# Kernel tuning notes

Measured on AMD Instinct MI355X. Metric: run time of the kernel, lower is better.

The kernel has to match this reference:

```python
"""Hybrid streaming-encoder residual block (1 layer).

Parallel token mixers on one RMS-normalised input, merged by per-channel sigmoid gates:
  A: chunked gMLP spatial gating. u * (W_s v + b) over blocks of 128 positions, with a
     chunk-causal (64-frame chunk) lower-block-triangular W_s per channel group.
  B: Griffin recurrent branch. Width-4 causal depthwise conv, then RG-LRU, times a GELU gate.
Then a dense SwiGLU channel mixer and a Gemma-3n style gated per-layer input embedding.
Every sub-layer uses sandwich RMSNorm.

Inputs:  x (BATCH, SEQ, D_MODEL), p (DEPTH, BATCH, SEQ, 256), per-layer weights stacked on DEPTH.
Output:  (BATCH, SEQ, D_MODEL)
"""
import jax, jax.numpy as jnp
from jax import lax

D_MODEL = 1024
BATCH = 8
SEQ = 8192
DEPTH = 1

CHUNK = 64
GMLP_BLOCK = 128
GMLP_WIDTH = D_MODEL
GMLP_GROUPS = 8
GMLP_GROUP_DIM = GMLP_WIDTH // GMLP_GROUPS
LRU_WIDTH = D_MODEL
LRU_HEADS = 16
LRU_HEAD_DIM = LRU_WIDTH // LRU_HEADS
CONV_WIDTH = 4
LRU_C = 8.0
D_FF = ((-(-8 * D_MODEL // 3) + 255) // 256) * 256
PLE_DIM = 256
EPS = 1e-6
SPLITS = (GMLP_WIDTH, 2 * GMLP_WIDTH, 2 * GMLP_WIDTH + LRU_WIDTH,
          2 * GMLP_WIDTH + 2 * LRU_WIDTH, 2 * GMLP_WIDTH + 2 * LRU_WIDTH + D_MODEL)
IN_COLS = 2 * GMLP_WIDTH + 2 * LRU_WIDTH + 2 * D_MODEL


def rms_norm(x, g):
    xf = x.astype(jnp.float32)
    y = xf * lax.rsqrt(jnp.mean(xf * xf, axis=-1, keepdims=True) + EPS)
    return (y * g.astype(jnp.float32)).astype(x.dtype)


def layer_norm(x, g, b):
    xf = x.astype(jnp.float32)
    mu = jnp.mean(xf, axis=-1, keepdims=True)
    var = jnp.mean(jnp.square(xf - mu), axis=-1, keepdims=True)
    y = (xf - mu) * lax.rsqrt(var + EPS)
    return (y * g.astype(jnp.float32) + b.astype(jnp.float32)).astype(x.dtype)


def gmlp_spatial_gate(u, v, ln_g, ln_b, w_s, b_s):
    bsz, seq, _ = v.shape
    n_blk = seq // GMLP_BLOCK
    v = layer_norm(v, ln_g, ln_b)
    vb = v.reshape(bsz, n_blk, GMLP_BLOCK, GMLP_GROUPS, GMLP_GROUP_DIM)
    chunk_id = jnp.arange(GMLP_BLOCK) // CHUNK
    mask = chunk_id[None, :] <= chunk_id[:, None]
    w = jnp.where(mask[None], w_s, jnp.zeros_like(w_s))
    mixed = jnp.einsum('gij,bnjgc->bnigc', w, vb) + b_s.T[None, None, :, :, None]
    return u * mixed.reshape(bsz, seq, GMLP_WIDTH)


def causal_depthwise_conv(x, w, b):
    c = x.shape[-1]
    y = lax.conv_general_dilated(
        x, w[:, None, :].astype(x.dtype), window_strides=(1,),
        padding=[(CONV_WIDTH - 1, 0)],
        dimension_numbers=('NWC', 'WIO', 'NWC'), feature_group_count=c)
    return y + b


def block_diag_linear(x, w, b):
    bsz, seq, _ = x.shape
    xh = x.reshape(bsz, seq, LRU_HEADS, LRU_HEAD_DIM)
    y = jnp.einsum('bshi,hij->bshj', xh, w).reshape(bsz, seq, LRU_WIDTH)
    return y + b


def rg_lru(x, w_r, b_r, w_i, b_i, lam):
    r = jax.nn.sigmoid(block_diag_linear(x, w_r, b_r).astype(jnp.float32))
    i = jax.nn.sigmoid(block_diag_linear(x, w_i, b_i).astype(jnp.float32))
    log_a = -LRU_C * r * jax.nn.softplus(-lam.astype(jnp.float32))
    a = jnp.exp(log_a)
    gated_x = jnp.sqrt(-jnp.expm1(2.0 * log_a)) * (i * x.astype(jnp.float32))

    def combine(left, right):
        a1, h1 = left
        a2, h2 = right
        return a1 * a2, a2 * h1 + h2

    _, h = lax.associative_scan(combine, (a, gated_x), axis=1)
    return h.astype(x.dtype)


def setup_inputs(seed: int = 0) -> dict:
    key = jax.random.key(seed)
    ks = iter(jax.random.split(key, 40))

    def nrm(shape, fan_in):
        return jax.random.normal(next(ks), shape, jnp.float32) * (fan_in ** -0.5)

    def gain(shape):
        return 1.0 + 0.05 * jax.random.normal(next(ks), shape, jnp.float32)

    def bias(shape, scale=0.02):
        return scale * jax.random.normal(next(ks), shape, jnp.float32)

    L = DEPTH
    x = jax.random.normal(next(ks), (BATCH, SEQ, D_MODEL), jnp.float32)
    p = jax.random.normal(next(ks), (L, BATCH, SEQ, PLE_DIM), jnp.float32)
    a0 = jax.random.uniform(next(ks), (L, LRU_WIDTH), jnp.float32, minval=0.9, maxval=0.999)
    s = a0 ** (1.0 / LRU_C)
    lru_lambda = jnp.log(s) - jnp.log1p(-s)
    return {
        "x": x,
        "p": p,
        "norm_mix_pre": gain((L, D_MODEL)),
        "norm_mix_post": gain((L, D_MODEL)),
        "w_in": nrm((L, D_MODEL, IN_COLS), D_MODEL),
        "gmlp_ln_g": gain((L, GMLP_WIDTH)),
        "gmlp_ln_b": bias((L, GMLP_WIDTH)),
        "gmlp_w_s": nrm((L, GMLP_GROUPS, GMLP_BLOCK, GMLP_BLOCK), GMLP_BLOCK),
        "gmlp_b_s": 1.0 + 0.1 * jax.random.normal(next(ks), (L, GMLP_GROUPS, GMLP_BLOCK), jnp.float32),
        "conv_w": nrm((L, CONV_WIDTH, LRU_WIDTH), CONV_WIDTH),
        "conv_b": bias((L, LRU_WIDTH)),
        "lru_w_r": nrm((L, LRU_HEADS, LRU_HEAD_DIM, LRU_HEAD_DIM), LRU_HEAD_DIM),
        "lru_b_r": bias((L, LRU_WIDTH)),
        "lru_w_i": nrm((L, LRU_HEADS, LRU_HEAD_DIM, LRU_HEAD_DIM), LRU_HEAD_DIM),
        "lru_b_i": bias((L, LRU_WIDTH)),
        "lru_lambda": lru_lambda,
        "w_branch_a": nrm((L, GMLP_WIDTH, D_MODEL), GMLP_WIDTH),
        "w_branch_b": nrm((L, LRU_WIDTH, D_MODEL), LRU_WIDTH),
        "w_out": nrm((L, D_MODEL, D_MODEL), D_MODEL),
        "norm_ffn_pre": gain((L, D_MODEL)),
        "norm_ffn_post": gain((L, D_MODEL)),
        "ffn_w_gate": nrm((L, D_MODEL, D_FF), D_MODEL),
        "ffn_w_up": nrm((L, D_MODEL, D_FF), D_MODEL),
        "ffn_w_down": nrm((L, D_FF, D_MODEL), D_FF),
        "norm_ple_pre": gain((L, D_MODEL)),
        "norm_ple_post": gain((L, D_MODEL)),
        "ple_w_in": nrm((L, PLE_DIM, D_MODEL), PLE_DIM),
        "ple_w_gate": nrm((L, D_MODEL, D_MODEL), D_MODEL),
    }


def reference(x, p, norm_mix_pre, norm_mix_post, w_in, gmlp_ln_g, gmlp_ln_b, gmlp_w_s,
              gmlp_b_s, conv_w, conv_b, lru_w_r, lru_b_r, lru_w_i, lru_b_i, lru_lambda,
              w_branch_a, w_branch_b, w_out, norm_ffn_pre, norm_ffn_post, ffn_w_gate,
              ffn_w_up, ffn_w_down, norm_ple_pre, norm_ple_post, ple_w_in, ple_w_gate):
    for l in range(DEPTH):
        h = rms_norm(x, norm_mix_pre[l])
        z = h @ w_in[l]
        u, v, xr, yr, ga, gb = jnp.split(z, SPLITS, axis=-1)
        a_out = gmlp_spatial_gate(jax.nn.gelu(u), jax.nn.gelu(v), gmlp_ln_g[l], gmlp_ln_b[l],
                                  gmlp_w_s[l], gmlp_b_s[l])
        xr = causal_depthwise_conv(xr, conv_w[l], conv_b[l])
        b_out = rg_lru(xr, lru_w_r[l], lru_b_r[l], lru_w_i[l], lru_b_i[l], lru_lambda[l]) * jax.nn.gelu(yr)
        merged = jax.nn.sigmoid(ga) * (a_out @ w_branch_a[l]) + jax.nn.sigmoid(gb) * (b_out @ w_branch_b[l])
        x = x + rms_norm(merged @ w_out[l], norm_mix_post[l])
        h = rms_norm(x, norm_ffn_pre[l])
        f = (jax.nn.silu(h @ ffn_w_gate[l]) * (h @ ffn_w_up[l])) @ ffn_w_down[l]
        x = x + rms_norm(f, norm_ffn_post[l])
        gate = jax.nn.sigmoid(rms_norm(x, norm_ple_pre[l]) @ ple_w_gate[l])
        e = p[l] @ ple_w_in[l]
        x = x + rms_norm(gate * e, norm_ple_post[l])
    return x
```

## Files before the change

kernel.hip:

```cpp
#include <hip/hip_runtime.h>
#include <hip/hip_cooperative_groups.h>
#include <cstdio>
#include <cstdint>
namespace cg = cooperative_groups;
#ifndef REP_MASK
#define REP_MASK 0
#endif
#ifndef MK_ONE
#define MK_ONE 1
#endif
namespace pg8 {
#define PG8_LAS __attribute__((address_space(3)))
typedef unsigned short bf16_t;
typedef short bf16x8 __attribute__((ext_vector_type(8)));
typedef float f32x4 __attribute__((ext_vector_type(4)));
typedef unsigned u32x4 __attribute__((ext_vector_type(4)));
constexpr int BM = 256, BK = 64, HALF = 128, HTB = HALF * BK * 2  , STAGE_BYTES = 8 * HTB, NXCD = 8, WGM = 8;

__host__ __device__ __forceinline__ int lds_byte(int r, int c) { const int st = (r >> 4) * 2 + (c >> 5), rr = r & 15, cc = c & 31, ob = rr * 64 + cc * 2; return st * 1024 + (ob ^ (((ob >> 9) & 1) << 5)); }
__host__ __device__ __forceinline__ void stage_rc(int b, int& R, int& C) { const int st = b / 1024, sb = b % 1024, swz = sb ^ (((sb >> 9) & 1) << 5); R = (st >> 1) * 16 + swz / 64; C = (st & 1) * 32 + (swz % 64) / 2; }
__host__ __device__ __forceinline__ int perm32(int rho) { const int n = rho >> 4, i = rho & 15; return 8 * (i >> 2) + 4 * n + (i & 3); }

struct Unit { int pm, pn; };
struct Gemm { const bf16_t* A; const bf16_t* Bt; int M, N, K, lda; };
// ... 175 lines not shown
            } else if (mode == 2) {
#pragma unroll
                for (int e = 0; e < 4; ++e) { v0[e] = fsigmoid(v0[e]); v1[e] = fsigmoid(v1[e]); }
            }
            *(u32x4*)(Zs + row * ZLD + (col & 1023)) = pack8(v0, v1);
        EPI_LOOP_END
    }
};
struct EpiPlain {
    static constexpr bool PERM = true, AFTER_DRAIN = false; bf16_t* O; int ldc;
    __device__ __forceinline__ void operator()(const f32x4 (&acc)[2][2][4][2], const Unit& u, int wr, int wc, int fr, int fq) const {
        EPI_LOOP_BEGIN
            *(u32x4*)(O + row * ldc + col) = pack8(v0, v1);
        EPI_LOOP_END
    }
};
__device__ __forceinline__ void mul8(f32x4& v0, f32x4& v1, const u32x4 w) { v0[0] *= bf_lo(w.x); v0[1] *= bf_hi(w.x); v0[2] *= bf_lo(w.y); v0[3] *= bf_hi(w.y); v1[0] *= bf_lo(w.z); v1[1] *= bf_hi(w.z); v1[2] *= bf_lo(w.w); v1[3] *= bf_hi(w.w); }
__device__ __forceinline__ void add8(f32x4& v0, f32x4& v1, const u32x4 w) { v0[0] += bf_lo(w.x); v0[1] += bf_hi(w.x); v0[2] += bf_lo(w.y); v0[3] += bf_hi(w.y); v1[0] += bf_lo(w.z); v1[1] += bf_hi(w.z); v1[2] += bf_lo(w.w); v1[3] += bf_hi(w.w); }
template <bool ADD> struct EpiGate {
    static constexpr bool PERM = true, AFTER_DRAIN = false; bf16_t* O; const bf16_t* G; int ld;
    __device__ __forceinline__ void operator()(const f32x4 (&acc)[2][2][4][2], const Unit& u, int wr, int wc, int fr, int fq) const {
        const int row0 = u.pm * 256 + wr * 64 + fr, col0 = u.pn * 256 + wc * 32 + 8 * fq;
#pragma unroll
        for (int ai = 0; ai < 2; ++ai) {
            u32x4 gw[4][2], ow[4][2];
#pragma unroll
            for (int m = 0; m < 4; ++m)
#pragma unroll
                for (int bj = 0; bj < 2; ++bj) { const size_t off = (size_t)(row0 + ai * 128 + m * 16) * ld + col0 + bj * 128; gw[m][bj] = *(const u32x4*)(G + off); if (ADD) ow[m][bj] = *(const u32x4*)(O + off); }
#pragma unroll
            for (int m = 0; m < 4; ++m)
#pragma unroll
                for (int bj = 0; bj < 2; ++bj) { const size_t off = (size_t)(row0 + ai * 128 + m * 16) * ld + col0 + bj * 128; f32x4 v0 = acc[ai][bj][m][0], v1 = acc[ai][bj][m][1];
                    mul8(v0, v1, gw[m][bj]); if (ADD) add8(v0, v1, ow[m][bj]);
                    *(u32x4*)(O + off) = pack8(v0, v1); }
        }
    }
};
struct EpiSwiglu {
    static constexpr bool PERM = true, AFTER_DRAIN = false; bf16_t* O;
    __device__ __forceinline__ void operator()(const f32x4 (&acc)[2][2][4][2], const Unit& u, int wr, int wc, int fr, int fq) const {
        EPI_LOOP_BEGIN
            const int hid = u.pn * 128 + bj * 64 + wc * 16 + 4 * fq; (void)col;
            f32x4 o;
#pragma unroll
            for (int e = 0; e < 4; ++e) o[e] = v0[e] * fsigmoid(v0[e]) * v1[e];
            u32x2 w; w.x = cvt_pk_bf16(o[0], o[1]); w.y = cvt_pk_bf16(o[2], o[3]);
            *(u32x2*)(O + row * DFF + hid) = w;
        EPI_LOOP_END
    }
};
struct EpiSigMul {
    static constexpr bool PERM = true, AFTER_DRAIN = false; bf16_t* O;
    __device__ __forceinline__ void operator()(const f32x4 (&acc)[2][2][4][2], const Unit& u, int wr, int wc, int fr, int fq) const {
        const int row0 = u.pm * 256 + wr * 64 + fr, col0 = u.pn * 256 + wc * 32 + 8 * fq;
#pragma unroll
        for (int ai = 0; ai < 2; ++ai) {
            u32x4 ow[4][2];
#pragma unroll
            for (int m = 0; m < 4; ++m)
#pragma unroll
                for (int bj = 0; bj < 2; ++bj) ow[m][bj] = *(const u32x4*)(O + (size_t)(row0 + ai * 128 + m * 16) * DM + col0 + bj * 128);
#pragma unroll
            for (int m = 0; m < 4; ++m)
#pragma unroll
                for (int bj = 0; bj < 2; ++bj) { f32x4 v0 = acc[ai][bj][m][0], v1 = acc[ai][bj][m][1];
#pragma unroll
                    for (int e = 0; e < 4; ++e) { v0[e] = fsigmoid(v0[e]); v1[e] = fsigmoid(v1[e]); }
                    mul8(v0, v1, ow[m][bj]);
                    *(u32x4*)(O + (size_t)(row0 + ai * 128 + m * 16) * DM + col0 + bj * 128) = pack8(v0, v1); }
        }
    }
};

struct PanelOrder {
    int nN, pm;
    __device__ void init(int N, int pm_) { nN = N / 256; pm = pm_; }
    __device__ bool next(int i, Unit& u) const { if (i >= nN) return false; u.pm = pm; u.pn = i; return true; }
    __device__ __forceinline__ void a_ready(const Unit&) const {}
    __device__ __forceinline__ void done(const Unit&) const {}
};
template <int MODE> __device__ __forceinline__ void transpose_item(const float* W, int K, int N, bf16_t* WT, LAS float* scr, int item, int lane) {
    const int nblk = N / 32, kb = item / nblk, nb = item % nblk, k0 = 64 * kb, n0 = 32 * nb;
    float tv[32];
#pragma unroll
    for (int i = 0; i < 32; ++i) tv[i] = W[(size_t)(k0 + 2 * i + (lane >> 5)) * N + n0 + (lane & 31)];
#pragma unroll
    for (int i = 0; i < 32; ++i) scr[(2 * i + (lane >> 5)) * 33 + (lane & 31)] = tv[i];
    asm volatile("s_waitcnt lgkmcnt(0)" ::: "memory");
    const int c = lane & 7;
#pragma unroll
    for (int j = 0; j < 4; ++j) { const int n = (lane >> 3) + 8 * j; const LAS float* s = scr + (8 * c) * 33 + n;
        u32x4 o; o.x = cvt_pk_bf16(s[0 * 33], s[1 * 33]); o.y = cvt_pk_bf16(s[2 * 33], s[3 * 33]); o.z = cvt_pk_bf16(s[4 * 33], s[5 * 33]); o.w = cvt_pk_bf16(s[6 * 33], s[7 * 33]);
        const int ng = n0 + n; const int drow = (MODE == 0) ? ng : (256 * (ng >> 7) + 8 * ((ng & 127) >> 2) + (ng & 3) + 4 * (MODE - 1));
        *(u32x4*)(WT + (size_t)drow * K + k0 + 8 * c) = o; }
    asm volatile("s_waitcnt lgkmcnt(0)" ::: "memory");
}

struct Args { const float* in[28]; float* out; unsigned char* ws; int ph_lo, ph_hi; };

__device__ __forceinline__ void prologue(const __attribute__((address_space(4))) Args* ap, LAS unsigned char* lds, int gw, int NGW, int wave, int lane) {
    Args a;
    for (int i = 0; i < 28; ++i) a.in[i] = ap->in[i];
    a.out = ap->out; a.ws = ap->ws;
    unsigned char* ws = a.ws;
    LAS float* scr = (LAS float*)(lds + wave * 16384);
    constexpr int I_IN = 16 * (NIN / 32), I_SQ = 16 * 32, I_GU = 16 * (DFF / 32), I_DN = (DFF / 64) * 32, I_PI = 4 * 32;
    constexpr int NITEMS = I_IN + 4 * I_SQ + 2 * I_GU + I_DN + I_PI;
    for (int it = gw; it < NITEMS; it += NGW) {
        int r = it;
        if (r < I_IN) { transpose_item<0>(a.in[4], DM, NIN, (bf16_t*)(ws + WS_WIN), scr, r, lane); continue; } r -= I_IN;
        if (r < I_SQ) { transpose_item<0>(a.in[16], DM, DM, (bf16_t*)(ws + WS_WA), scr, r, lane); continue; } r -= I_SQ;
        if (r < I_SQ) { transpose_item<0>(a.in[17], DM, DM, (bf16_t*)(ws + WS_WB), scr, r, lane); continue; } r -= I_SQ;
        if (r < I_SQ) { transpose_item<0>(a.in[18], DM, DM, (bf16_t*)(ws + WS_WO), scr, r, lane); continue; } r -= I_SQ;
        if (r < I_SQ) { transpose_item<0>(a.in[27], DM, DM, (bf16_t*)(ws + WS_WPG), scr, r, lane); continue; } r -= I_SQ;
        if (r < I_GU) { transpose_item<1>(a.in[21], DM, DFF, (bf16_t*)(ws + WS_WGU), scr, r, lane); continue; } r -= I_GU;
        if (r < I_GU) { transpose_item<2>(a.in[22], DM, DFF, (bf16_t*)(ws + WS_WGU), scr, r, lane); continue; } r -= I_GU;
        if (r < I_DN) { transpose_item<0>(a.in[23], DFF, DM, (bf16_t*)(ws + WS_WDN), scr, r, lane); continue; } r -= I_DN;
        transpose_item<0>(a.in[26], PLE, DM, (bf16_t*)(ws + WS_WPIN), scr, r, lane);
    }
    const int gt = gw * 64 + lane, NGT = NGW * 64;
    { const float* wsrc = a.in[7]; bf16_t* d = (bf16_t*)(ws + WS_WSB);
      for (int e = gt; e < 8 * 128 * 128; e += NGT) { const int i = (e >> 7) & 127, j = e & 127; d[e] = ((j >> 6) <= (i >> 6)) ? f2bf(wsrc[e]) : (bf16_t)0; } }
    { bf16_t* d = (bf16_t*)(ws + WS_LRT); const float* cw = a.in[9];
      for (int e = gt; e < 2 * 16 * 4 * 64 * 64; e += NGT) { const int c = e & 63, j = (e >> 6) & 63, k = (e >> 12) & 3, hd = (e >> 14) & 15, which = e >> 18;
          const float* src = which ? a.in[13] : a.in[11]; d[e] = f2bf(cw[k * DM + hd * 64 + c] * src[hd * 4096 + c * 64 + j]); } }
    { float* d = (float*)(ws + WS_BIASP); const float* cb = a.in[10];
      for (int e = gw; e < 2 * DM; e += NGW) { const int which = e >> 10, ch = e & 1023, hd = ch >> 6, j = ch & 63; const float* w = (which ? a.in[13] : a.in[11]) + hd * 4096 + j;
          const float part = wave_sum(cb[hd * 64 + lane] * w[lane * 64]);
          if (lane == 0) d[e] = (which ? a.in[14] : a.in[12])[ch] + part; }
      for (int e = gt; e < DM; e += NGT) d[2 * DM + e] = 8.0f * 1.4426950408889634f * log1pf(expf(-a.in[15][e])); }
    { const f32x4* src = (const f32x4*)a.in[1]; u32x2* d = (u32x2*)(ws + WS_PB);
      for (int e = gt; e < M * PLE / 4; e += 4 * NGT) { f32x4 v[4];
#pragma unroll
          for (int i = 0; i < 4; ++i) v[i] = src[e + i * NGT < M * PLE / 4 ? e + i * NGT : e];
#pragma unroll
          for (int i = 0; i < 4; ++i) if (e + i * NGT < M * PLE / 4) { u32x2 w; w.x = cvt_pk_bf16(v[i][0], v[i][1]); w.y = cvt_pk_bf16(v[i][2], v[i][3]); d[e + i * NGT] = w; } } }
    { const float* x = a.in[0]; const float* g = a.in[2]; bf16_t* H = (bf16_t*)(ws + WS_H);
      f32x4 nx[4], gq[4];
#pragma unroll
      for (int j = 0; j < 4; ++j) { gq[j] = *(const f32x4*)(g + 256 * j + 4 * lane); nx[j] = *(const f32x4*)(x + (size_t)gw * DM + 256 * j + 4 * lane); }
      for (int m = gw; m < M; m += NGW) {
          f32x4 v[4]; float ss = 0.f;
#pragma unroll
          for (int j = 0; j < 4; ++j) { v[j] = nx[j]; ss += (v[j][0] * v[j][0] + v[j][1] * v[j][1]) + (v[j][2] * v[j][2] + v[j][3] * v[j][3]); }
          { const int mn = m + NGW < M ? m + NGW : m;
#pragma unroll
              for (int j = 0; j < 4; ++j) nx[j] = *(const f32x4*)(x + (size_t)mn * DM + 256 * j + 4 * lane); }
          const float rs = rsqrtf(wave_sum(ss) * (1.f / DM) + EPS);
#pragma unroll
          for (int j = 0; j < 4; ++j) { const f32x4 gg = gq[j]; u32x2 w; w.x = cvt_pk_bf16(v[j][0] * rs * gg[0], v[j][1] * rs * gg[1]); w.y = cvt_pk_bf16(v[j][2] * rs * gg[2], v[j][3] * rs * gg[3]);
              *(u32x2*)(H + (size_t)m * DM + 256 * j + 4 * lane) = w; }
      } }
}

template <bool XIN_BF16, bool XOUT_BF16>
__device__ __forceinline__ void norm_pass(const unsigned char* xin, size_t xin_pitch, const bf16_t* y, int ldy, const float* g1, unsigned char* xo, size_t xo_pitch, const float* g2, bf16_t* hn, int wave, int lane) {
    u32x4 yq[2], xb[2]; f32x4 xf[2][2];
    f32x4 G1[2][2], G2[2][2];
#pragma unroll
    for (int j = 0; j < 2; ++j) { const int c0 = 512 * j + 8 * lane; G1[j][0] = *(const f32x4*)(g1 + c0); G1[j][1] = *(const f32x4*)(g1 + c0 + 4);
        if (g2) { G2[j][0] = *(const f32x4*)(g2 + c0); G2[j][1] = *(const f32x4*)(g2 + c0 + 4); } else { G2[j][0] = G1[j][0]; G2[j][1] = G1[j][1]; } }
#define NP_LOAD(r_) do { _Pragma("unroll") for (int j = 0; j < 2; ++j) { const int c0 = 512 * j + 8 * lane; yq[j] = *(const u32x4*)(y + (size_t)(r_) * ldy + c0); \
        if (XIN_BF16) xb[j] = *(const u32x4*)(xin + (size_t)(r_) * xin_pitch + 2 * c0); \
        else { xf[j][0] = *(const f32x4*)(xin + (size_t)(r_) * xin_pitch + 4 * c0); xf[j][1] = *(const f32x4*)(xin + (size_t)(r_) * xin_pitch + 4 * c0 + 16); } } } while (0)
    NP_LOAD(wave);
    for (int r = wave; r < 256; r += NWAVES) {
        float yv[16], xv[16]; float ss = 0.f;
#pragma unroll
        for (int j = 0; j < 2; ++j) { const u32x4 w = yq[j];
            yv[8 * j + 0] = bf_lo(w.x); yv[8 * j + 1] = bf_hi(w.x); yv[8 * j + 2] = bf_lo(w.y); yv[8 * j + 3] = bf_hi(w.y); yv[8 * j + 4] = bf_lo(w.z); yv[8 * j + 5] = bf_hi(w.z); yv[8 * j + 6] = bf_lo(w.w); yv[8 * j + 7] = bf_hi(w.w);
            if (XIN_BF16) { const u32x4 a = xb[j];
                xv[8 * j + 0] = bf_lo(a.x); xv[8 * j + 1] = bf_hi(a.x); xv[8 * j + 2] = bf_lo(a.y); xv[8 * j + 3] = bf_hi(a.y); xv[8 * j + 4] = bf_lo(a.z); xv[8 * j + 5] = bf_hi(a.z); xv[8 * j + 6] = bf_lo(a.w); xv[8 * j + 7] = bf_hi(a.w);
            } else {
#pragma unroll
                for (int e = 0; e < 4; ++e) { xv[8 * j + e] = xf[j][0][e]; xv[8 * j + 4 + e] = xf[j][1][e]; } } }
        NP_LOAD(r + NWAVES < 256 ? r + NWAVES : r);
#pragma unroll
        for (int e = 0; e < 16; ++e) ss += yv[e] * yv[e];
        const float rs = rsqrtf(wave_sum(ss) * (1.f / DM) + EPS);
        float s2 = 0.f;
#pragma unroll
        for (int j = 0; j < 2; ++j) { const int c0 = 512 * j + 8 * lane; const f32x4 ga = G1[j][0], gb = G1[j][1];
#pragma unroll
            for (int e = 0; e < 4; ++e) { xv[8 * j + e] += yv[8 * j + e] * rs * ga[e]; xv[8 * j + 4 + e] += yv[8 * j + 4 + e] * rs * gb[e]; }
            if (XOUT_BF16) { *(u32x4*)(xo + (size_t)r * xo_pitch + 2 * c0) = pack8((f32x4){xv[8 * j], xv[8 * j + 1], xv[8 * j + 2], xv[8 * j + 3]}, (f32x4){xv[8 * j + 4], xv[8 * j + 5], xv[8 * j + 6], xv[8 * j + 7]});
#pragma unroll
                for (int e = 0; e < 8; ++e) xv[8 * j + e] = bf1(f2bf(xv[8 * j + e]));
            } else { *(f32x4*)(xo + (size_t)r * xo_pitch + 4 * c0) = (f32x4){xv[8 * j], xv[8 * j + 1], xv[8 * j + 2], xv[8 * j + 3]};
                *(f32x4*)(xo + (size_t)r * xo_pitch + 4 * c0 + 16) = (f32x4){xv[8 * j + 4], xv[8 * j + 5], xv[8 * j + 6], xv[8 * j + 7]}; } }
        if (hn) {
#pragma unroll
            for (int e = 0; e < 16; ++e) s2 += xv[e] * xv[e];
            const float r2 = rsqrtf(wave_sum(s2) * (1.f / DM) + EPS);
#pragma unroll
            for (int j = 0; j < 2; ++j) { const int c0 = 512 * j + 8 * lane; const f32x4 ga = G2[j][0], gb = G2[j][1];
                f32x4 o0, o1;
#pragma unroll
                for (int e = 0; e < 4; ++e) { o0[e] = xv[8 * j + e] * r2 * ga[e]; o1[e] = xv[8 * j + 4 + e] * r2 * gb[e]; }
                *(u32x4*)(hn + (size_t)r * DM + c0) = pack8(o0, o1); }
        }
    }
#undef NP_LOAD
}
#define LDS_BARRIER() do { asm volatile("s_waitcnt lgkmcnt(0)" ::: "memory"); __builtin_amdgcn_s_barrier(); asm volatile("" ::: "memory"); } while (0)
typedef short s16x4 __attribute__((ext_vector_type(4)));
__device__ __forceinline__ void mixerA_unit(LAS unsigned char* lds, int blk, const bf16_t* Z, bf16_t* AO, const bf16_t* WSB, const float* ln_g, const float* ln_b, const float* b_s) {
    const int tid = threadIdx.x, wave = __builtin_amdgcn_readfirstlane(tid >> 6), lane = tid & 63, fr = lane & 15, fq = lane >> 4;
    LAS float* st = (LAS float*)lds;
    LAS bf16_t* Wl = (LAS bf16_t*)(lds + 1024);
    LAS bf16_t* Vn = Wl + 128 * 136;
    const size_t row0 = (size_t)blk * 128;
    const int cc = tid & 15;
    u32x4 wq[4], vq[4]; f32x4 lg0, lg1, lb0, lb1;
#define MA_PREFETCH(g) do { _Pragma("unroll") for (int it = 0; it < 4; ++it) { const int q = tid + 512 * it; wq[it] = *(const u32x4*)(WSB + (g) * 16384 + (q >> 4) * 128 + (q & 15) * 8); \
        vq[it] = *(const u32x4*)(Z + (row0 + (tid >> 4) + 32 * it) * ZLD + ZSEC + (g) * 128 + cc * 8); } \
        lg0 = *(const f32x4*)(ln_g + (g) * 128 + cc * 8); lg1 = *(const f32x4*)(ln_g + (g) * 128 + cc * 8 + 4); lb0 = *(const f32x4*)(ln_b + (g) * 128 + cc * 8); lb1 = *(const f32x4*)(ln_b + (g) * 128 + cc * 8 + 4); } while (0)
    MA_PREFETCH(0);
#pragma unroll 8
    for (int rr = 0; rr < 16; ++rr) {
        const int r = 16 * wave + rr; const bf16_t* vp = Z + (row0 + r) * ZLD + ZSEC + lane * 16;
        const u32x4 w0 = *(const u32x4*)vp, w1 = *(const u32x4*)(vp + 8);
        float f[16] = {bf_lo(w0.x), bf_hi(w0.x), bf_lo(w0.y), bf_hi(w0.y), bf_lo(w0.z), bf_hi(w0.z), bf_lo(w0.w), bf_hi(w0.w), bf_lo(w1.x), bf_hi(w1.x), bf_lo(w1.y), bf_hi(w1.y), bf_lo(w1.z), bf_hi(w1.z), bf_lo(w1.w), bf_hi(w1.w)};
        float s = 0.f, q = 0.f;
#pragma unroll
        for (int e = 0; e < 16; ++e) { s += f[e]; q += f[e] * f[e]; }
#pragma unroll
        for (int o = 1; o < 64; o <<= 1) { s += __shfl_xor(s, o); q += __shfl_xor(q, o); }
        const float mean = s * (1.f / 1024.f); const float var = fmaxf(q * (1.f / 1024.f) - mean * mean, 0.f);
        if (lane == 0) { st[2 * r] = mean; st[2 * r + 1] = rsqrtf(var + EPS); }
    }
    LDS_BARRIER();
    const unsigned vaddr = (unsigned)(uintptr_t)(Vn + (8 * fq + (fr >> 2)) * 136 + 16 * wave + 4 * (fr & 3));
    for (int g = 0; g < 8; ++g) {
#pragma unroll
        for (int it = 0; it < 4; ++it) { const int q = tid + 512 * it; *(LAS u32x4*)(Wl + (q >> 4) * 136 + (q & 15) * 8) = wq[it]; }
#pragma unroll
        for (int it = 0; it < 4; ++it) { const int j = (tid >> 4) + 32 * it; const u32x4 w = vq[it]; const float mu = st[2 * j], rs = st[2 * j + 1];
            const f32x4 o0 = (f32x4){(bf_lo(w.x) - mu) * rs * lg0[0] + lb0[0], (bf_hi(w.x) - mu) * rs * lg0[1] + lb0[1], (bf_lo(w.y) - mu) * rs * lg0[2] + lb0[2], (bf_hi(w.y) - mu) * rs * lg0[3] + lb0[3]};
            const f32x4 o1 = (f32x4){(bf_lo(w.z) - mu) * rs * lg1[0] + lb1[0], (bf_hi(w.z) - mu) * rs * lg1[1] + lb1[1], (bf_lo(w.w) - mu) * rs * lg1[2] + lb1[2], (bf_hi(w.w) - mu) * rs * lg1[3] + lb1[3]};
            *(LAS u32x4*)(Vn + j * 136 + cc * 8) = pack8(o0, o1); }
        LDS_BARRIER();
        u32x2 uq[8]; float bsv[8];
#pragma unroll
        for (int it = 0; it < 8; ++it) { uq[it] = *(const u32x2*)(Z + (row0 + 16 * it + fr) * ZLD + g * 128 + 16 * wave + 4 * fq); bsv[it] = b_s[g * 128 + 16 * it + fr]; }
        asm volatile("" ::: "memory");
        MA_PREFETCH(g < 7 ? g + 1 : 7);
        s16x4 t00, t01, t10, t11, t20, t21, t30, t31;
        asm volatile("ds_read_b64_tr_b16 %0, %8\n\tds_read_b64_tr_b16 %1, %8 offset:1088\n\tds_read_b64_tr_b16 %2, %8 offset:8704\n\tds_read_b64_tr_b16 %3, %8 offset:9792\n\t"
                     "ds_read_b64_tr_b16 %4, %8 offset:17408\n\tds_read_b64_tr_b16 %5, %8 offset:18496\n\tds_read_b64_tr_b16 %6, %8 offset:26112\n\tds_read_b64_tr_b16 %7, %8 offset:27200\n\ts_waitcnt lgkmcnt(0)"
                     : "=&v"(t00), "=&v"(t01), "=&v"(t10), "=&v"(t11), "=&v"(t20), "=&v"(t21), "=&v"(t30), "=&v"(t31) : "v"(vaddr) : "memory");
        bf16x8 avk[4];
        avk[0] = __builtin_shufflevector(t00, t01, 0, 1, 2, 3, 4, 5, 6, 7); avk[1] = __builtin_shufflevector(t10, t11, 0, 1, 2, 3, 4, 5, 6, 7);
        avk[2] = __builtin_shufflevector(t20, t21, 0, 1, 2, 3, 4, 5, 6, 7); avk[3] = __builtin_shufflevector(t30, t31, 0, 1, 2, 3, 4, 5, 6, 7);
        f32x4 acc[8];
#pragma unroll
        for (int it = 0; it < 8; ++it) acc[it] = (f32x4){0.f, 0.f, 0.f, 0.f};
#pragma unroll
        for (int k = 0; k < 4; ++k) {
#pragma unroll
            for (int it = 0; it < 8; ++it) { if (it < 4 && k >= 2) continue;
                const bf16x8 bv = *(const LAS bf16x8*)(Wl + (16 * it + fr) * 136 + 32 * k + 8 * fq);
                acc[it] = __builtin_amdgcn_mfma_f32_16x16x32_bf16(avk[k], bv, acc[it], 0, 0, 0); } }
#pragma unroll
        for (int it = 0; it < 8; ++it) { const float bs = bsv[it]; const u32x2 uw = uq[it];
            u32x2 o; o.x = cvt_pk_bf16(bf_lo(uw.x) * (acc[it][0] + bs), bf_hi(uw.x) * (acc[it][1] + bs)); o.y = cvt_pk_bf16(bf_lo(uw.y) * (acc[it][2] + bs), bf_hi(uw.y) * (acc[it][3] + bs));
            *(u32x2*)(AO + (row0 + 16 * it + fr) * DM + g * 128 + 16 * wave + 4 * fq) = o; }
        LDS_BARRIER();
    }
#undef MA_PREFETCH
}

typedef float f32x16 __attribute__((ext_vector_type(16)));
__device__ __forceinline__ void mixerB_unit(LAS unsigned char* lds, int unit, const bf16_t* Z, bf16_t* BO, const bf16_t* LRT, const float* BIASP, const float* conv_w, const float* conv_b) {
    const int tid = threadIdx.x, wave = __builtin_amdgcn_readfirstlane(tid >> 6), lane = tid & 63, l31 = lane & 31, hh = lane >> 5;
    const int b = unit >> 5, hd = (unit >> 1) & 15, half = unit & 1, ch0 = hd * 64, jo = half * 32;
    const bool is_c = wave < 4;
    constexpr int NT = SEQ / 128;
    LAS bf16_t* wl = (LAS bf16_t*)lds;
    LAS bf16_t* xrl = (LAS bf16_t*)(lds + 36864);
    LAS float* cwl = (LAS float*)(lds + 74592);
    LAS float* alb = (LAS float*)(lds + 75616);
    LAS float* gil = (LAS float*)(lds + 112480);
    LAS float* sA = (LAS float*)(lds + 130912);
    LAS float* sH = sA + 256;
    LAS float* cry = sH + 256;
#pragma unroll
    for (int it = 0; it < 4; ++it) { const int q = tid + 512 * it, row = q >> 3, c8 = q & 7, gate = row >> 7, k = (row >> 5) & 3, j = row & 31;
        *(LAS u32x4*)(wl + row * 72 + c8 * 8) = *(const u32x4*)(LRT + ((size_t)((gate * 16 + hd) * 4 + k) * 64 + jo + j) * 64 + c8 * 8); }
    if (tid < 128) cwl[tid] = conv_w[(tid >> 5) * DM + ch0 + jo + (tid & 31)];
    else if (tid < 192) { const int wq = (tid - 128) >> 5, ch = ch0 + jo + (tid & 31); cwl[128 + (tid - 128)] = BIASP[wq * DM + ch]; cwl[192 + (tid - 128)] = wq ? conv_b[ch] : BIASP[2 * DM + ch]; }
    if (tid < 64) cry[tid] = 0.f;
    const int sid = tid & 255, sc = sid & 31, seg = sid >> 5;
    const bf16_t* xbase = Z + ((size_t)b * SEQ + (sid >> 3)) * ZLD + 2 * ZSEC + ch0 + (sid & 7) * 8;
    const bf16_t* xhalo = Z + ((size_t)b * SEQ + (sid < 24 ? (sid >> 3) : 0)) * ZLD + 2 * ZSEC + ch0 + (sid & 7) * 8 - (ptrdiff_t)3 * ZLD;
    const bf16_t* gbase = Z + ((size_t)b * SEQ + 16 * seg) * ZLD + 3 * ZSEC + ch0 + jo + sc;
    bf16_t* obase = BO + ((size_t)b * SEQ + 16 * seg) * DM + ch0 + jo + sc;
    u32x4 rq[4], hq; unsigned gy[16];
#define MB_LOAD_RAW(tile) do { const bf16_t* xp_ = xbase + (size_t)(tile) * 128 * ZLD; _Pragma("unroll") for (int it = 0; it < 4; ++it) rq[it] = *(const u32x4*)(xp_ + (size_t)(32 * it) * ZLD); \
        hq = *(const u32x4*)(xhalo + (size_t)((tile) > 0 ? (tile) : 1) * 128 * ZLD); } while (0)
#define MB_STORE_RAW(buf) do { LAS bf16_t* xd_ = xrl + (buf) * 9432; _Pragma("unroll") for (int it = 0; it < 4; ++it) *(LAS u32x4*)(xd_ + (3 + (sid >> 3) + 32 * it) * 72 + (sid & 7) * 8) = rq[it]; \
        if (sid < 24) *(LAS u32x4*)(xd_ + (sid >> 3) * 72 + (sid & 7) * 8) = hq; } while (0)
#define MB_LOAD_GY(tile) do { _Pragma("unroll") for (int s_ = 0; s_ < 16; ++s_) gy[s_] = (unsigned)gbase[((size_t)(tile) * 128 + s_) * ZLD]; } while (0)
#define MB_GATE(GATE, buf, dst) do { const LAS bf16_t* xs_ = xrl + (buf) * 9432; const int t_ = 32 * wave + l31; \
        f32x16 acc_; _Pragma("unroll") for (int e_ = 0; e_ < 16; ++e_) acc_[e_] = 0.f; \
        _Pragma("unroll") for (int ks = 0; ks < 16; ++ks) { const bf16x8 wv_ = *(const LAS bf16x8*)(wl + (((GATE) * 4 + (ks >> 2)) * 32 + l31) * 72 + 16 * (ks & 3) + 8 * hh); \
            const bf16x8 xb_ = *(const LAS bf16x8*)(xs_ + (t_ + (ks >> 2)) * 72 + 16 * (ks & 3) + 8 * hh); \
            acc_ = __builtin_amdgcn_mfma_f32_32x32x16_bf16(wv_, xb_, acc_, 0, 0, 0); } \
        const LAS float* bsl_ = cwl + 128 + (GATE) * 32; const LAS float* c2l_ = cwl + 192 + (GATE) * 32; \
        if ((GATE) == 0) { \
            _Pragma("unroll") for (int i = 0; i < 4; ++i) { f32x4 o_; const f32x4 bs_ = *(const LAS f32x4*)(bsl_ + 8 * i + 4 * hh), c2_ = *(const LAS f32x4*)(c2l_ + 8 * i + 4 * hh); \
                _Pragma("unroll") for (int j = 0; j < 4; ++j) o_[j] = __builtin_amdgcn_exp2f(-c2_[j] * fsigmoid(acc_[4 * i + j] + bs_[j])); \
                *(LAS f32x4*)((dst) + t_ * 36 + 8 * i + 4 * hh) = o_; } \
        } else { \
            _Pragma("unroll") for (int i = 0; i < 4; ++i) { f32x4 xc_ = *(const LAS f32x4*)(c2l_ + 8 * i + 4 * hh); const f32x4 bs_ = *(const LAS f32x4*)(bsl_ + 8 * i + 4 * hh); \
                _Pragma("unroll") for (int k = 0; k < 4; ++k) { const u32x2 w_ = *(const LAS u32x2*)(xs_ + (t_ + k) * 72 + jo + 8 * i + 4 * hh); const f32x4 cw_ = *(const LAS f32x4*)(cwl + k * 32 + 8 * i + 4 * hh); \
                    xc_[0] += cw_[0] * bf_lo(w_.x); xc_[1] += cw_[1] * bf_hi(w_.x); xc_[2] += cw_[2] * bf_lo(w_.y); xc_[3] += cw_[3] * bf_hi(w_.y); } \
                f32x4 o_; \
                _Pragma("unroll") for (int j = 0; j < 4; ++j) o_[j] = fsigmoid(acc_[4 * i + j] + bs_[j]) * xc_[j]; \
                *(LAS f32x4*)((dst) + t_ * 36 + 8 * i + 4 * hh) = o_; } \
        } } while (0)
    if (!is_c) { MB_LOAD_RAW(0); hq = (u32x4){0u, 0u, 0u, 0u}; MB_STORE_RAW(0); MB_LOAD_RAW(1); MB_STORE_RAW(1); MB_LOAD_RAW(2); MB_LOAD_GY(0); }
    LDS_BARRIER();
    if (is_c) { MB_GATE(0, 0, alb); MB_GATE(1, 0, gil); }
    LDS_BARRIER();
    float a16[16], g16[16];
    for (int tile = 0; tile < NT; ++tile) {
        if (is_c) { if (tile + 1 < NT) MB_GATE(0, (tile + 1) & 1, alb + ((tile + 1) & 1) * 4608); }
        else {
            const LAS float* al = alb + (tile & 1) * 4608; float A = 1.f, Hh = 0.f;
#pragma unroll
            for (int s = 0; s < 16; ++s) { const float av = al[(16 * seg + s) * 36 + sc]; a16[s] = av; g16[s] = __builtin_amdgcn_sqrtf(fmaxf(1.0f - av * av, 0.f)) * gil[(16 * seg + s) * 36 + sc]; A *= av; Hh = av * Hh + g16[s]; }
            sA[seg * 32 + sc] = A; sH[seg * 32 + sc] = Hh;
            MB_STORE_RAW(tile & 1);
            MB_LOAD_RAW(tile + 3 < NT ? tile + 3 : NT - 1);
        }
        LDS_BARRIER();
        if (is_c) { if (tile + 1 < NT) MB_GATE(1, (tile + 1) & 1, gil); }
        else {
            float h = cry[(tile & 1) * 32 + sc];
#pragma unroll
            for (int s = 0; s < 7; ++s) { const float As = sA[s * 32 + sc], Hs = sH[s * 32 + sc]; h = (s < seg) ? As * h + Hs : h; }
            bf16_t* op = obase + (size_t)tile * 128 * DM;
#pragma unroll
            for (int s = 0; s < 16; ++s) { h = a16[s] * h + g16[s]; op[(size_t)s * DM] = f2bf(h * __builtin_bit_cast(float, gy[s] << 16)); }
            if (seg == 7) cry[((tile + 1) & 1) * 32 + sc] = h;
            MB_LOAD_GY(tile + 1 < NT ? tile + 1 : NT - 1);
        }
        LDS_BARRIER();
    }
#undef MB_LOAD_RAW
#undef MB_STORE_RAW
#undef MB_LOAD_GY
#undef MB_GATE
}

__device__ __forceinline__ void grid_barrier(unsigned* bar) {
    asm volatile("s_waitcnt vmcnt(0)" ::: "memory");
    __syncthreads();
    if (threadIdx.x == 0) {
        __builtin_amdgcn_fence(__ATOMIC_RELEASE, "agent");
        const unsigned G = gridDim.x;
        const unsigned old = __hip_atomic_fetch_add(bar, 1u, __ATOMIC_RELAXED, __HIP_MEMORY_SCOPE_AGENT);
        const unsigned target = (old / G + 1u) * G;
        while (__hip_atomic_load(bar, __ATOMIC_RELAXED, __HIP_MEMORY_SCOPE_AGENT) < target) __builtin_amdgcn_s_sleep(2);
        __builtin_amdgcn_fence(__ATOMIC_ACQUIRE, "agent");
        asm volatile("s_waitcnt vmcnt(0)" ::: "memory");
    }
    __syncthreads();
}
typedef const __attribute__((address_space(4))) Args* KArgs;
__device__ __forceinline__ KArgs kargs() {
#if defined(__HIP_DEVICE_COMPILE__)
    auto p0 = __builtin_amdgcn_kernarg_segment_ptr(); KArgs p = (KArgs)p0; asm volatile("" : "+s"(p)); return p;
#else
    return nullptr;
#endif
}
constexpr int NPHASE = 12;
__global__ void __launch_bounds__(NTHR, 2) fwd_kernel(Args args) {
    extern __shared__ __attribute__((aligned(16))) unsigned char lds_raw[];
    LAS unsigned char* lds = (LAS unsigned char*)lds_raw;
    const int lo = args.ph_lo, hi = args.ph_hi;
#define IN(k) (lo <= (k) && (k) < hi)
#define SEAM(k) do { if (IN(k) && IN((k) + 1)) { if ((k) == 0) cg::this_grid().sync(); else grid_barrier((unsigned*)kargs()->ws); } } while (0)
#define PH KArgs ka = kargs(); unsigned char* ws = ka->ws; bf16_t* Z = (bf16_t*)(ws + WS_Z); bf16_t* H = (bf16_t*)(ws + WS_H); const int G = gridDim.x, bx = blockIdx.x; (void)Z; (void)H; (void)G; (void)bx;
#define WV const int lane = threadIdx.x & 63, wave = __builtin_amdgcn_readfirstlane(threadIdx.x >> 6);
    typedef pg8::StaticOrder SO;
    typedef PanelOrder PO;
    if (IN(0)) { PH WV prologue(ka, lds, bx * NWAVES + wave, G * NWAVES, wave, lane); __syncthreads(); }
    SEAM(0);
    if (IN(1)) { PH pg8::Gemm g{H, (const bf16_t*)(ws + WS_WIN), M, NIN, DM, DM}; SO S; S.init(M, NIN, G, bx); EpiZ E{Z};
        pg8::gemm_phase<EpiZ, SO, true, true>(lds, g, S, E); }
    SEAM(1);
    if (IN(2)) { PH mixerB_unit(lds, ((((bx >> 4) << 3) | (bx & 7)) << 1) | ((bx >> 3) & 1), Z, (bf16_t*)ka->out + (size_t)M * DM, (const bf16_t*)(ws + WS_LRT), (const float*)(ws + WS_BIASP), ka->in[9], ka->in[10]); }
    if (IN(3)) { PH for (int u = bx; u < M / 128; u += G) mixerA_unit(lds, u, Z, (bf16_t*)ka->out, (const bf16_t*)(ws + WS_WSB), ka->in[5], ka->in[6], ka->in[8]); }
    SEAM(3);
    if (IN(4)) { PH
        { SO S; S.init(M, DM, G, bx); pg8::Gemm g{(const bf16_t*)ka->out, (const bf16_t*)(ws + WS_WA), M, DM, DM, DM}; EpiGate<false> E{Z + ZSEC, Z + 4 * ZSEC, ZLD}; pg8::gemm_phase<EpiGate<false>, SO, true, true>(lds, g, S, E); }
        __syncthreads();
        { SO S; S.init(M, DM, G, bx); pg8::Gemm g{(const bf16_t*)ka->out + (size_t)M * DM, (const bf16_t*)(ws + WS_WB), M, DM, DM, DM}; EpiGate<true> E{Z + ZSEC, Z + 5 * ZSEC, ZLD}; pg8::gemm_phase<EpiGate<true>, SO, true, true>(lds, g, S, E); }
        __syncthreads();
    }
    SEAM(4);
    if (IN(5)) { PH PO S; S.init(DM, bx); pg8::Gemm g{Z + ZSEC, (const bf16_t*)(ws + WS_WO), M, DM, DM, ZLD}; EpiPlain E{Z + 2 * ZSEC, ZLD}; pg8::gemm_phase<EpiPlain, PO, true, true>(lds, g, S, E); __syncthreads(); }
    if (IN(6)) { PH WV norm_pass<false, true>((const unsigned char*)(ka->in[0] + (size_t)bx * 256 * DM), (size_t)DM * 4, Z + 2 * ZSEC + (size_t)bx * 256 * ZLD, ZLD, ka->in[3], (unsigned char*)ka->out + ((size_t)bx << 20), (size_t)DM * 2, ka->in[19], H + (size_t)bx * 256 * DM, wave, lane); }
    SEAM(6);
    if (IN(7)) { PH pg8::Gemm g{H, (const bf16_t*)(ws + WS_WGU), M, NGU, DM, DM}; SO S; S.init(M, NGU, G, bx); EpiSwiglu E{(bf16_t*)(ws + WS_ACT)};
        pg8::gemm_phase<EpiSwiglu, SO, true, true>(lds, g, S, E); }
    SEAM(7);
    if (IN(8)) { PH pg8::Gemm g{(const bf16_t*)(ws + WS_ACT), (const bf16_t*)(ws + WS_WDN), M, DM, DFF, DFF}; SO S; S.init(M, DM, G, bx); EpiPlain E{(bf16_t*)(ws + WS_F), DM};
        pg8::gemm_phase<EpiPlain, SO, true, true>(lds, g, S, E); }
    SEAM(8);
    if (IN(9)) { PH WV bf16_t* F = (bf16_t*)(ws + WS_F) + (size_t)bx * 256 * DM; norm_pass<true, true>((const unsigned char*)ka->out + ((size_t)bx << 20), (size_t)DM * 2, F, DM, ka->in[20], (unsigned char*)F, (size_t)DM * 2, ka->in[24], H + (size_t)bx * 256 * DM, wave, lane); __syncthreads(); }
    if (IN(10)) { PH
        { PO S; S.init(DM, bx); pg8::Gemm g{(const bf16_t*)(ws + WS_PB), (const bf16_t*)(ws + WS_WPIN), M, DM, PLE, PLE}; EpiPlain E{(bf16_t*)(ws + WS_GE), DM}; pg8::gemm_phase<EpiPlain, PO, true, true>(lds, g, S, E); }
        __syncthreads();
        { PO S; S.init(DM, bx); pg8::Gemm g{H, (const bf16_t*)(ws + WS_WPG), M, DM, DM, DM}; EpiSigMul E{(bf16_t*)(ws + WS_GE)}; pg8::gemm_phase<EpiSigMul, PO, true, true>(lds, g, S, E); }
        __syncthreads();
    }
    if (IN(11)) { PH WV norm_pass<true, false>((const unsigned char*)(ws + WS_F) + (size_t)bx * 256 * DM * 2, (size_t)DM * 2, (const bf16_t*)(ws + WS_GE) + (size_t)bx * 256 * DM, DM, ka->in[25], (unsigned char*)(ka->out + (size_t)bx * 256 * DM), (size_t)DM * 4, nullptr, nullptr, wave, lane); }
#undef PH
#undef WV
#undef IN
#undef SEAM
}

extern "C" void kernel_launch(void* const* d_in, const int* in_sizes, int n_in, void* d_out, int out_size, void* d_ws, size_t ws_size, hipStream_t stream) {
    static int grid = 0;
    if (grid == 0) {
        if (n_in != 28 || in_sizes[0] != M * DM || out_size != M * DM || ws_size < WS_END) { fprintf(stderr, "kernel_launch: unexpected shapes (n_in %d, in0 %d, out %d, ws %zu)\n", n_in, n_in > 0 ? in_sizes[0] : -1, out_size, ws_size); grid = -1; return; }
        int dev = 0, cus = 0, per_cu = 0;
        if (hipGetDevice(&dev) != hipSuccess || hipDeviceGetAttribute(&cus, hipDeviceAttributeMultiprocessorCount, dev) != hipSuccess) { grid = -1; return; }
        if (hipFuncSetAttribute((const void*)fwd_kernel, hipFuncAttributeMaxDynamicSharedMemorySize, LDS_BYTES) != hipSuccess) { fprintf(stderr, "kernel_launch: hipFuncSetAttribute failed\n"); grid = -1; return; }
        if (hipOccupancyMaxActiveBlocksPerMultiprocessor(&per_cu, (const void*)fwd_kernel, NTHR, LDS_BYTES) != hipSuccess || per_cu < 1) { fprintf(stderr, "kernel_launch: occupancy query says %d\n", per_cu); per_cu = 1; }
        (void)hipGetLastError();
        grid = cus * 1;
        if (grid != M / 256) { fprintf(stderr, "kernel_launch: built for a 256-CU device (one workgroup per 256-row panel); got %d CUs\n", cus); grid = -1; return; }
    }
    if (grid < 0) return;
    if (hipMemsetAsync(d_ws, 0, 256, stream) != hipSuccess) { fprintf(stderr, "kernel_launch: memset failed\n"); return; }
    Args a{};
    for (int i = 0; i < 28; ++i) a.in[i] = (const float*)d_in[i];
    a.out = (float*)d_out; a.ws = (unsigned char*)d_ws;
#if MK_ONE
    a.ph_lo = 0; a.ph_hi = NPHASE;
    void* kargs[] = {&a};
    hipError_t e = hipLaunchCooperativeKernel((const void*)fwd_kernel, dim3(grid), dim3(NTHR), kargs, LDS_BYTES, stream);
    if (e != hipSuccess) fprintf(stderr, "kernel_launch: cooperative launch failed: %s (grid %d)\n", hipGetErrorString(e), grid);
#else
    for (int k = 0; k < NPHASE; ++k) for (int rep = 0; rep < 1 + ((REP_MASK >> k) & 1); ++rep) { a.ph_lo = k; a.ph_hi = k + 1; hipLaunchKernelGGL(fwd_kernel, dim3(grid), dim3(NTHR), LDS_BYTES, stream, a); }
#endif
}
```

Measured before the change: 3.186 ms.

## Software-pipeline RG-LRU gate MFMAs with split accumulators across tiles

Splits the fused gate macro into separate MFMA and elementwise stages. The compute waves now issue the next gate's matrix products while finishing the previous gate's sigmoid/exp and conv epilogue, shifting the r-gate MFMA one stage earlier across the tile loop. Each gate's K loop now uses two independent accumulators, summed in the epilogue, which breaks the serial MFMA dependency chain; sched_barriers keep instruction groups apart. The cost is four live 16-wide accumulators, which raises VGPR pressure, plus redundant gate work on the final tile now that the last-tile guard is gone.

New measurement: 3.164 ms. No clear change (-0.7%).

```diff
diff --git a/kernel.hip b/kernel.hip
--- a/kernel.hip
+++ b/kernel.hip
@@ -501,31 +501,33 @@
 #define MB_STORE_RAW(buf) do { LAS bf16_t* xd_ = xrl + (buf) * 9432; _Pragma("unroll") for (int it = 0; it < 4; ++it) *(LAS u32x4*)(xd_ + (3 + (sid >> 3) + 32 * it) * 72 + (sid & 7) * 8) = rq[it]; \
         if (sid < 24) *(LAS u32x4*)(xd_ + (sid >> 3) * 72 + (sid & 7) * 8) = hq; } while (0)
 #define MB_LOAD_GY(tile) do { _Pragma("unroll") for (int s_ = 0; s_ < 16; ++s_) gy[s_] = (unsigned)gbase[((size_t)(tile) * 128 + s_) * ZLD]; } while (0)
-#define MB_GATE(GATE, buf, dst) do { const LAS bf16_t* xs_ = xrl + (buf) * 9432; const int t_ = 32 * wave + l31; \
-        f32x16 acc_; _Pragma("unroll") for (int e_ = 0; e_ < 16; ++e_) acc_[e_] = 0.f; \
-        _Pragma("unroll") for (int ks = 0; ks < 16; ++ks) { const bf16x8 wv_ = *(const LAS bf16x8*)(wl + (((GATE) * 4 + (ks >> 2)) * 32 + l31) * 72 + 16 * (ks & 3) + 8 * hh); \
-            const bf16x8 xb_ = *(const LAS bf16x8*)(xs_ + (t_ + (ks >> 2)) * 72 + 16 * (ks & 3) + 8 * hh); \
-            acc_ = __builtin_amdgcn_mfma_f32_32x32x16_bf16(wv_, xb_, acc_, 0, 0, 0); } \
-        const LAS float* bsl_ = cwl + 128 + (GATE) * 32; const LAS float* c2l_ = cwl + 192 + (GATE) * 32; \
-        if ((GATE) == 0) { \
-            _Pragma("unroll") for (int i = 0; i < 4; ++i) { f32x4 o_; const f32x4 bs_ = *(const LAS f32x4*)(bsl_ + 8 * i + 4 * hh), c2_ = *(const LAS f32x4*)(c2l_ + 8 * i + 4 * hh); \
-                _Pragma("unroll") for (int j = 0; j < 4; ++j) o_[j] = __builtin_amdgcn_exp2f(-c2_[j] * fsigmoid(acc_[4 * i + j] + bs_[j])); \
-                *(LAS f32x4*)((dst) + t_ * 36 + 8 * i + 4 * hh) = o_; } \
-        } else { \
-            _Pragma("unroll") for (int i = 0; i < 4; ++i) { f32x4 xc_ = *(const LAS f32x4*)(c2l_ + 8 * i + 4 * hh); const f32x4 bs_ = *(const LAS f32x4*)(bsl_ + 8 * i + 4 * hh); \
-                _Pragma("unroll") for (int k = 0; k < 4; ++k) { const u32x2 w_ = *(const LAS u32x2*)(xs_ + (t_ + k) * 72 + jo + 8 * i + 4 * hh); const f32x4 cw_ = *(const LAS f32x4*)(cwl + k * 32 + 8 * i + 4 * hh); \
-                    xc_[0] += cw_[0] * bf_lo(w_.x); xc_[1] += cw_[1] * bf_hi(w_.x); xc_[2] += cw_[2] * bf_lo(w_.y); xc_[3] += cw_[3] * bf_hi(w_.y); } \
-                f32x4 o_; \
-                _Pragma("unroll") for (int j = 0; j < 4; ++j) o_[j] = fsigmoid(acc_[4 * i + j] + bs_[j]) * xc_[j]; \
-                *(LAS f32x4*)((dst) + t_ * 36 + 8 * i + 4 * hh) = o_; } \
-        } } while (0)
+    const int t_ = 32 * wave + l31;
+#define MB_MFMA(GATE, buf, a0_, a1_) do { const LAS bf16_t* xs_ = xrl + (buf) * 9432; _Pragma("unroll") for (int e_ = 0; e_ < 16; ++e_) { a0_[e_] = 0.f; a1_[e_] = 0.f; } \
+        _Pragma("unroll") for (int ks = 0; ks < 16; ks += 2) { \
+            const bf16x8 w0_ = *(const LAS bf16x8*)(wl + (((GATE) * 4 + (ks >> 2)) * 32 + l31) * 72 + 16 * (ks & 3) + 8 * hh), x0_ = *(const LAS bf16x8*)(xs_ + (t_ + (ks >> 2)) * 72 + 16 * (ks & 3) + 8 * hh); \
+            const bf16x8 w1_ = *(const LAS bf16x8*)(wl + (((GATE) * 4 + ((ks + 1) >> 2)) * 32 + l31) * 72 + 16 * ((ks + 1) & 3) + 8 * hh), x1_ = *(const LAS bf16x8*)(xs_ + (t_ + ((ks + 1) >> 2)) * 72 + 16 * ((ks + 1) & 3) + 8 * hh); \
+            a0_ = __builtin_amdgcn_mfma_f32_32x32x16_bf16(w0_, x0_, a0_, 0, 0, 0); a1_ = __builtin_amdgcn_mfma_f32_32x32x16_bf16(w1_, x1_, a1_, 0, 0, 0); \
+            if ((ks & 2) != 0) __builtin_amdgcn_sched_barrier(0); } \
+        } while (0)
+#define MB_EW_R(accA, accB, dst) do { const LAS float* bsl_ = cwl + 128; const LAS float* c2l_ = cwl + 192; \
+        _Pragma("unroll") for (int i = 0; i < 4; ++i) { f32x4 o_; const f32x4 bs_ = *(const LAS f32x4*)(bsl_ + 8 * i + 4 * hh), c2_ = *(const LAS f32x4*)(c2l_ + 8 * i + 4 * hh); \
+            _Pragma("unroll") for (int j = 0; j < 4; ++j) o_[j] = __builtin_amdgcn_exp2f(-c2_[j] * fsigmoid(((accA)[4 * i + j] + (accB)[4 * i + j]) + bs_[j])); \
+            *(LAS f32x4*)((dst) + t_ * 36 + 8 * i + 4 * hh) = o_; } } while (0)
+#define MB_EW_I(accA, accB, buf, dst) do { const LAS bf16_t* xs_ = xrl + (buf) * 9432; const LAS float* bsl_ = cwl + 160; const LAS float* c2l_ = cwl + 224; \
+        _Pragma("unroll") for (int i = 0; i < 4; ++i) { f32x4 xc_ = *(const LAS f32x4*)(c2l_ + 8 * i + 4 * hh); const f32x4 bs_ = *(const LAS f32x4*)(bsl_ + 8 * i + 4 * hh); \
+            _Pragma("unroll") for (int k = 0; k < 4; ++k) { const u32x2 w_ = *(const LAS u32x2*)(xs_ + (t_ + k) * 72 + jo + 8 * i + 4 * hh); const f32x4 cw_ = *(const LAS f32x4*)(cwl + k * 32 + 8 * i + 4 * hh); \
+                xc_[0] += cw_[0] * bf_lo(w_.x); xc_[1] += cw_[1] * bf_hi(w_.x); xc_[2] += cw_[2] * bf_lo(w_.y); xc_[3] += cw_[3] * bf_hi(w_.y); } \
+            f32x4 o_; \
+            _Pragma("unroll") for (int j = 0; j < 4; ++j) o_[j] = fsigmoid(((accA)[4 * i + j] + (accB)[4 * i + j]) + bs_[j]) * xc_[j]; \
+            *(LAS f32x4*)((dst) + t_ * 36 + 8 * i + 4 * hh) = o_; } } while (0)
     if (!is_c) { MB_LOAD_RAW(0); hq = (u32x4){0u, 0u, 0u, 0u}; MB_STORE_RAW(0); MB_LOAD_RAW(1); MB_STORE_RAW(1); MB_LOAD_RAW(2); MB_LOAD_GY(0); }
     LDS_BARRIER();
-    if (is_c) { MB_GATE(0, 0, alb); MB_GATE(1, 0, gil); }
+    f32x16 accR0, accR1, accI0, accI1;
+    if (is_c) { MB_MFMA(0, 0, accR0, accR1); MB_MFMA(1, 0, accI0, accI1); MB_EW_R(accR0, accR1, alb); MB_EW_I(accI0, accI1, 0, gil); MB_MFMA(0, 1, accR0, accR1); }
     LDS_BARRIER();
     float a16[16], g16[16];
     for (int tile = 0; tile < NT; ++tile) {
-        if (is_c) { if (tile + 1 < NT) MB_GATE(0, (tile + 1) & 1, alb + ((tile + 1) & 1) * 4608); }
+        if (is_c) { MB_MFMA(1, (tile + 1) & 1, accI0, accI1); MB_EW_R(accR0, accR1, alb + ((tile + 1) & 1) * 4608); }
         else {
             const LAS float* al = alb + (tile & 1) * 4608; float A = 1.f, Hh = 0.f;
 #pragma unroll
@@ -535,7 +537,7 @@
             MB_LOAD_RAW(tile + 3 < NT ? tile + 3 : NT - 1);
         }
         LDS_BARRIER();
-        if (is_c) { if (tile + 1 < NT) MB_GATE(1, (tile + 1) & 1, gil); }
+        if (is_c) { MB_MFMA(0, tile & 1, accR0, accR1); MB_EW_I(accI0, accI1, (tile + 1) & 1, gil); }
         else {
             float h = cry[(tile & 1) * 32 + sc];
 #pragma unroll
@@ -551,7 +553,9 @@
 #undef MB_LOAD_RAW
 #undef MB_STORE_RAW
 #undef MB_LOAD_GY
-#undef MB_GATE
+#undef MB_MFMA
+#undef MB_EW_R
+#undef MB_EW_I
 }
 
 __device__ __forceinline__ void grid_barrier(unsigned* bar) {
```
